# Kernel tuning notes

Hardware: AMD Instinct MI355X
Metric: run time of the kernel (lower is better)

The kernel has to match this reference:

```python
"""Hybrid autoregressive decoder trunk of DEPTH post-norm (DeepNorm) layers.

Each layer is one mixer sub-layer made of three parallel head groups that all read
the same layer input (the previous layer's LayerNorm output):
  A: gated short convolution (width-3 depthwise, LFM2/Hymba style), 1/4 of mixing width
  B: sliding-window (128) grouped-query attention with learned per-head sinks, NoPE, 1/2
  C: Griffin RG-LRU after a width-4 causal depthwise conv, 1/4
One combined input projection produces every branch input and a SiLU gate path per branch.
Each branch output is RMS-normalised, multiplied by SiLU(gate), concatenated over head groups
and sent through one output projection; then x <- LayerNorm(alpha * x + out).

Inputs : x (BATCH, SEQ, D_MODEL) float32; per-layer parameters stacked on a leading DEPTH axis.
Output : (BATCH, SEQ, D_MODEL).
"""
import jax
import jax.numpy as jnp
from jax import lax
import numpy as np

D_MODEL = 4096
BATCH = 4
SEQ = 2048
DEPTH = 4

W_A = D_MODEL // 4
W_B = D_MODEL // 2
W_C = D_MODEL // 4
D_MIX = W_A + W_B + W_C
HEAD_DIM = 64
N_Q_HEADS = W_B // HEAD_DIM
KV_GROUP = 8
N_KV_HEADS = N_Q_HEADS // KV_GROUP
KV_W = N_KV_HEADS * HEAD_DIM
WINDOW = 128
BLOCK = 128
CONV_A = 3
CONV_C = 4
N_RG_HEADS = 8
RG_BLOCK = W_C // N_RG_HEADS
RG_C = 8.0
IN_W = 4 * W_A + (W_B + 2 * KV_W + W_B) + 2 * W_C
DEEPNORM_ALPHA = (2.0 * DEPTH) ** 0.25
DEEPNORM_BETA = (8.0 * DEPTH) ** -0.25
LN_EPS = 1e-5
RMS_EPS = 1e-6
NEG_INF = -1e30


def layer_norm(x, g, b):
    xf = x.astype(jnp.float32)
    mu = xf.mean(-1, keepdims=True)
    var = jnp.mean(jnp.square(xf - mu), -1, keepdims=True)
    y = (xf - mu) * lax.rsqrt(var + LN_EPS) * g.astype(jnp.float32) + b.astype(jnp.float32)
    return y.astype(x.dtype)


def rms_norm(x, g):
    xf = x.astype(jnp.float32)
    y = xf * lax.rsqrt(jnp.mean(xf * xf, -1, keepdims=True) + RMS_EPS) * g.astype(jnp.float32)
    return y.astype(x.dtype)


def causal_depthwise_conv(u, w):
    K = w.shape[0]
    S = u.shape[1]
    up = jnp.pad(u, ((0, 0), (K - 1, 0), (0, 0)))
    y = up[:, 0:S] * w[0]
    for k in range(1, K):
        y = y + up[:, k:k + S] * w[k]
    return y


def sliding_window_attention(q, k, v, sinks):
    B, S = q.shape[0], q.shape[1]
    nb = S // BLOCK
    qb = q.reshape(B, nb, BLOCK, N_KV_HEADS, KV_GROUP, HEAD_DIM)

    def with_prev(t):
        tb = t.reshape(B, nb, BLOCK, N_KV_HEADS, HEAD_DIM)
        prev = jnp.pad(tb, ((0, 0), (1, 0), (0, 0), (0, 0), (0, 0)))[:, :-1]
        return jnp.concatenate([prev, tb], axis=2)

    kk = with_prev(k)
    vv = with_prev(v)
    s = jnp.einsum("bnqhgd,bnkhd->bnhgqk", qb, kk).astype(jnp.float32) * (HEAD_DIM ** -0.5)
    qi = jnp.arange(BLOCK)[:, None]
    kj = jnp.arange(2 * BLOCK)[None, :]
    dist = qi + BLOCK - kj
    band = (dist >= 0) & (dist < WINDOW)
    blk = jnp.arange(nb)[:, None, None]
    valid = band[None] & ((blk > 0) | (kj[None] >= BLOCK))
    s = jnp.where(valid[None, :, None, None], s, NEG_INF)
    sink = sinks.astype(jnp.float32).reshape(N_KV_HEADS, KV_GROUP)[None, None, :, :, None, None]
    m = jnp.maximum(s.max(-1, keepdims=True), sink)
    p = jnp.exp(s - m)
    p = p / (p.sum(-1, keepdims=True) + jnp.exp(sink - m))
    o = jnp.einsum("bnhgqk,bnkhd->bnqhgd", p.astype(v.dtype), vv)
    return o.reshape(B, S, N_Q_HEADS * HEAD_DIM)


def rg_lru(xc, w_r, b_r, w_i, b_i, lam):
    B, S, _ = xc.shape
    xh = xc.reshape(B, S, N_RG_HEADS, RG_BLOCK)
    r = jax.nn.sigmoid(jnp.einsum("bshi,hij->bshj", xh, w_r).reshape(B, S, W_C) + b_r)
    i = jax.nn.sigmoid(jnp.einsum("bshi,hij->bshj", xh, w_i).reshape(B, S, W_C) + b_i)
    log_a = RG_C * r.astype(jnp.float32) * jax.nn.log_sigmoid(lam.astype(jnp.float32))
    a = jnp.exp(log_a)
    u = jnp.sqrt(-jnp.expm1(2.0 * log_a)) * (i * xc).astype(jnp.float32)

    def combine(c1, c2):
        a1, b1 = c1
        a2, b2 = c2
        return a1 * a2, a2 * b1 + b2

    _, hs = lax.associative_scan(combine, (a, u), axis=1)
    return hs.astype(xc.dtype)


def hybrid_layer(x, w_in, conv_a_w, sinks, conv_c_w, conv_c_b, gate_r_w, gate_r_b,
                 gate_i_w, gate_i_b, rg_lambda, norm_a, norm_b, norm_c, w_out, ln_g, ln_b):
    B, S, _ = x.shape
    h = jnp.einsum("bsd,de->bse", x, w_in)
    sizes = [W_A, W_A, W_A, W_A, W_B, KV_W, KV_W, W_B, W_C, W_C]
    offs = np.cumsum(sizes)[:-1].tolist()
    a_b, a_c, a_x, a_g, q, k, v, b_g, c_x, c_g = jnp.split(h, offs, axis=-1)
    y_a = a_b * causal_depthwise_conv(a_c * a_x, conv_a_w)
    y_b = sliding_window_attention(q.reshape(B, S, N_Q_HEADS, HEAD_DIM),
                                   k.reshape(B, S, N_KV_HEADS, HEAD_DIM),
                                   v.reshape(B, S, N_KV_HEADS, HEAD_DIM), sinks)
    xc = causal_depthwise_conv(c_x, conv_c_w) + conv_c_b
    y_c = rg_lru(xc, gate_r_w, gate_r_b, gate_i_w, gate_i_b, rg_lambda)
    mix = jnp.concatenate([rms_norm(y_a, norm_a) * jax.nn.silu(a_g),
                           rms_norm(y_b, norm_b) * jax.nn.silu(b_g),
                           rms_norm(y_c, norm_c) * jax.nn.silu(c_g)], axis=-1)
    out = jnp.einsum("bse,ed->bsd", mix, w_out)
    return layer_norm(DEEPNORM_ALPHA * x + out, ln_g, ln_b)


def setup_inputs(seed: int = 0) -> dict:
    key = jax.random.key(seed)
    ks = jax.random.split(key, 20)
    f32 = jnp.float32
    x = jax.random.normal(ks[0], (BATCH, SEQ, D_MODEL), f32)
    w_in = jax.random.normal(ks[1], (DEPTH, D_MODEL, IN_W), f32) * D_MODEL ** -0.5
    conv_a_w = jax.random.normal(ks[2], (DEPTH, CONV_A, W_A), f32) * CONV_A ** -0.5
    sinks = jax.random.normal(ks[3], (DEPTH, N_Q_HEADS), f32) * 0.5
    conv_c_w = jax.random.normal(ks[4], (DEPTH, CONV_C, W_C), f32) * CONV_C ** -0.5
    conv_c_b = jax.random.normal(ks[5], (DEPTH, W_C), f32) * 0.01
    gate_r_w = jax.random.normal(ks[6], (DEPTH, N_RG_HEADS, RG_BLOCK, RG_BLOCK), f32) * RG_BLOCK ** -0.5
    gate_r_b = jax.random.normal(ks[7], (DEPTH, W_C), f32) * 0.01
    gate_i_w = jax.random.normal(ks[8], (DEPTH, N_RG_HEADS, RG_BLOCK, RG_BLOCK), f32) * RG_BLOCK ** -0.5
    gate_i_b = jax.random.normal(ks[9], (DEPTH, W_C), f32) * 0.01
    a_pow_c = jax.random.uniform(ks[10], (DEPTH, W_C), f32, minval=0.9, maxval=0.999)
    a0 = a_pow_c ** (1.0 / RG_C)
    rg_lambda = jnp.log(a0) - jnp.log1p(-a0)
    norm_a = 1.0 + 0.01 * jax.random.normal(ks[11], (DEPTH, W_A), f32)
    norm_b = 1.0 + 0.01 * jax.random.normal(ks[12], (DEPTH, W_B), f32)
    norm_c = 1.0 + 0.01 * jax.random.normal(ks[13], (DEPTH, W_C), f32)
    w_out = jax.random.normal(ks[14], (DEPTH, D_MIX, D_MODEL), f32) * (D_MIX ** -0.5) * DEEPNORM_BETA
    ln_g = 1.0 + 0.01 * jax.random.normal(ks[15], (DEPTH, D_MODEL), f32)
    ln_b = 0.01 * jax.random.normal(ks[16], (DEPTH, D_MODEL), f32)
    return {"x": x, "w_in": w_in, "conv_a_w": conv_a_w, "sinks": sinks,
            "conv_c_w": conv_c_w, "conv_c_b": conv_c_b,
            "gate_r_w": gate_r_w, "gate_r_b": gate_r_b,
            "gate_i_w": gate_i_w, "gate_i_b": gate_i_b, "rg_lambda": rg_lambda,
            "norm_a": norm_a, "norm_b": norm_b, "norm_c": norm_c,
            "w_out": w_out, "ln_g": ln_g, "ln_b": ln_b}


def reference(x, w_in, conv_a_w, sinks, conv_c_w, conv_c_b, gate_r_w, gate_r_b,
              gate_i_w, gate_i_b, rg_lambda, norm_a, norm_b, norm_c, w_out, ln_g, ln_b):
    for l in range(DEPTH):
        x = hybrid_layer(x, w_in[l], conv_a_w[l], sinks[l], conv_c_w[l], conv_c_b[l],
                         gate_r_w[l], gate_r_b[l], gate_i_w[l], gate_i_b[l], rg_lambda[l],
                         norm_a[l], norm_b[l], norm_c[l], w_out[l], ln_g[l], ln_b[l])
    return x
```

## Files before the change

### kernel.hip

```cpp
#include <hip/hip_runtime.h>
#include <cstdio>
#include <cstdint>
namespace pg8 {
#define PG8_LAS __attribute__((address_space(3)))
typedef unsigned short bf16_t;
typedef short bf16x8 __attribute__((ext_vector_type(8)));
typedef float f32x4 __attribute__((ext_vector_type(4)));
typedef float f32x2 __attribute__((ext_vector_type(2)));
typedef unsigned u32x4 __attribute__((ext_vector_type(4)));
constexpr int BM = 256, BK = 64, HALF = 128, HTB = HALF * BK * 2  , STAGE_BYTES = 8 * HTB, NXCD = 8, WGM = 8;

__host__ __device__ __forceinline__ int lds_byte(int r, int c) { const int st = (r >> 4) * 2 + (c >> 5), rr = r & 15, cc = c & 31, ob = rr * 64 + cc * 2; return st * 1024 + (ob ^ (((ob >> 9) & 1) << 5)); }
__host__ __device__ __forceinline__ void stage_rc(int b, int& R, int& C) { const int st = b / 1024, sb = b % 1024, swz = sb ^ (((sb >> 9) & 1) << 5); R = (st >> 1) * 16 + swz / 64; C = (st & 1) * 32 + (swz % 64) / 2; }
__host__ __device__ __forceinline__ int perm32(int rho) { const int n = rho >> 4, i = rho & 15; return 8 * (i >> 2) + 4 * n + (i & 3); }

struct Unit { int pm, pn; };
struct Gemm { const bf16_t* A; const bf16_t* Bt; int M, N, K, ld; };

struct StaticOrder {
    int nM, nN, nwg, G, c;
    __host__ __device__ void init(int M, int N, int G_, int c_) { nM = M / BM; nN = N / BM; nwg = nM * nN; G = G_; c = c_; }
    __host__ __device__ bool next(int i, Unit& u) const {
        const long L = (long)i * G + c; if (L >= nwg) return false;
        int wgid = (int)L; { const int q = nwg / NXCD, r = nwg % NXCD, xcd = wgid % NXCD, off = wgid / NXCD; wgid = (xcd < r ? xcd * (q + 1) : r * (q + 1) + (xcd - r) * q) + off; }
// ... 162 lines not shown
        const char* nA = has_next ? (const char*)g.A + (size_t)nxt.pm * tstep : cA; const char* nB = has_next ? (const char*)g.Bt + (size_t)nxt.pn * tstep : cB;
        for (int t = 0; t < nt; t += 2) {
            const bool last = (t == nt - 2);
            const char* a1 = cA + (size_t)(t + 1) * kstep;
            const char* a2 = last ? nA : cA + (size_t)(t + 2) * kstep; const char* b2 = last ? nB : cB + (size_t)(t + 2) * kstep;
            const char* a3 = a2 + kstep; const char* b3 = b2 + kstep;
            if (last && has_next) S.a_ready(nxt);
            if constexpr (Epi::KSCALE) { if (t == Epi::KS1 || t == Epi::KS2) E.kscale(acc, ui, t == Epi::KS1 ? 0 : 1, wr, fr, lds); }
            if constexpr (SP2) {
            PG8_LDB(B0, 0, 0); PG8_LDB(B1, 0, 1); PG8_SCHED; PG8_LDA(At, 0, 0); PG8_STAGE(PG8_SA(1, 1), a1 + hstep, voffA);
            PG8_WAIT_V(8); PG8_WAIT_L(0); PG8_BAR; PG8_MMA(0, 0, At, B0); PG8_MMA(0, 1, At, B1); PG8_BAR; PG8_SCHED;
            PG8_LDA(At, 0, 1); PG8_STAGE(PG8_SB(0, 0), b2, voffB); PG8_STAGE(PG8_SB(0, 1), b2 + hstep, voffB); PG8_STAGE(PG8_SA(0, 0), a2, voffA);
            PG8_WAIT_V(8); PG8_WAIT_L(0); PG8_BAR; PG8_MMA(1, 0, At, B0); PG8_MMA(1, 1, At, B1); PG8_BAR; PG8_SCHED;
            PG8_LDB(B0, 1, 0); PG8_LDB(B1, 1, 1); PG8_SCHED; PG8_LDA(At, 1, 0); PG8_STAGE(PG8_SA(0, 1), a2 + hstep, voffA);
            PG8_WAIT_V(8); PG8_WAIT_L(0); PG8_BAR; PG8_MMA(0, 0, At, B0); PG8_MMA(0, 1, At, B1); PG8_BAR; PG8_SCHED;
            PG8_LDA(At, 1, 1); PG8_STAGE(PG8_SB(1, 0), b3, voffB); PG8_STAGE(PG8_SB(1, 1), b3 + hstep, voffB); PG8_STAGE(PG8_SA(1, 0), a3, voffA);
            PG8_WAIT_V(8); PG8_WAIT_L(0); PG8_BAR; PG8_MMA(1, 0, At, B0); PG8_MMA(1, 1, At, B1); PG8_BAR; PG8_SCHED;
            } else {
            PG8_LDB(B0, 0, 0); PG8_SCHED; PG8_LDA(At, 0, 0); PG8_STAGE(PG8_SA(1, 1), a1 + hstep, voffA);
            PG8_WAIT_L(8); PG8_BAR; PG8_WAIT_L(0); PG8_MMA(0, 0, At, B0); PG8_BAR; PG8_SCHED;
            PG8_LDB(B1, 0, 1); PG8_STAGE(PG8_SB(0, 0), b2, voffB);
            PG8_BAR; PG8_WAIT_L(0); PG8_MMA(0, 1, At, B1); PG8_BAR;
            PG8_LDA(At, 0, 1); PG8_STAGE(PG8_SA(0, 0), a2, voffA);
            PG8_BAR; PG8_WAIT_L(0); PG8_MMA(1, 0, At, B0); PG8_BAR; PG8_SCHED;
            PG8_STAGE(PG8_SB(0, 1), b2 + hstep, voffB);
            PG8_WAIT_V(6); PG8_BAR; PG8_MMA(1, 1, At, B1); PG8_BAR;
            PG8_LDB(B0, 1, 0); PG8_SCHED; PG8_LDA(At, 1, 0); PG8_STAGE(PG8_SA(0, 1), a2 + hstep, voffA);
            PG8_WAIT_L(8); PG8_BAR; PG8_WAIT_L(0); PG8_MMA(0, 0, At, B0); PG8_BAR; PG8_SCHED;
            PG8_LDB(B1, 1, 1); PG8_STAGE(PG8_SB(1, 0), b3, voffB);
            PG8_BAR; PG8_WAIT_L(0); PG8_MMA(0, 1, At, B1); PG8_BAR;
            PG8_LDA(At, 1, 1); PG8_STAGE(PG8_SA(1, 0), a3, voffA);
            PG8_BAR; PG8_WAIT_L(0); PG8_MMA(1, 0, At, B0); PG8_BAR; PG8_SCHED;
            PG8_STAGE(PG8_SB(1, 1), b3 + hstep, voffB);
            PG8_WAIT_V(6); PG8_BAR; PG8_MMA(1, 1, At, B1); PG8_BAR;
            }
        }
        if constexpr (ALIGN_EPI) { if (wr == 0) PG8_BAR; }
        if constexpr (!Epi::AFTER_DRAIN) { E(acc, cur, wr, wc, fr, fq, ui, lds); S.done(cur); }
        if (!has_next) break;
#pragma unroll
        for (int a = 0; a < 2; ++a)
#pragma unroll
            for (int b = 0; b < 2; ++b)
#pragma unroll
                for (int m = 0; m < 4; ++m)
#pragma unroll
                    for (int n = 0; n < 2; ++n) acc[a][b][m][n] = (f32x4){0.f, 0.f, 0.f, 0.f};
        cur = nxt; cA = nA; cB = nB; ++ui;
        if constexpr (ALIGN_EPI) { if (wr == 1) PG8_BAR; }
    }
    PG8_WAIT_V(0);
    if constexpr (!ALIGN_EPI) { if (wr == 0) PG8_BAR; }
    PG8_BAR;
    if constexpr (Epi::AFTER_DRAIN) { E.fused(acc, cur, wr, wc, fr, fq, lds, wid, lane); S.done(cur); }
#undef PG8_SA
#undef PG8_SB
#undef PG8_STAGE
#undef PG8_LDA
#undef PG8_LDB
#undef PG8_MMA
#undef PG8_WAIT_V
#undef PG8_WAIT_L
#undef PG8_BAR
#undef PG8_SCHED
}
}

typedef unsigned short bf16;
typedef unsigned v4u __attribute__((ext_vector_type(4)));
typedef unsigned v2u __attribute__((ext_vector_type(2)));
typedef float f32x4 __attribute__((ext_vector_type(4)));
constexpr int DM = 4096, NB = 4, SEQ = 2048, M = NB * SEQ, DEPTH = 4;
constexpr int WA = 1024, WB = 2048, WC = 1024, DMIX = 4096, HD = 64, NQH = 32, KVG = 8, NKV = 4;
constexpr int INW = 10752;
constexpr int LDK = 4096 + 64;
constexpr int OFF_AB = 0, OFF_AC = 1024, OFF_AX = 2048, OFF_AG = 3072, OFF_Q = 4096, OFF_K = 6144, OFF_V = 6400, OFF_BG = 6656, OFF_CX = 8704, OFF_CG = 9728;
constexpr int MIX_C = 0, MIX_B = 1024, MIX_A = 3072;
constexpr size_t CTL_SS = 65536;
constexpr size_t CTL_BYTES = 3u << 20, CTL_GR = 2u << 20;
constexpr size_t WS_WG = 8u << 20;
constexpr size_t CTL_GV = CTL_SS + (size_t)DEPTH * 2 * M * 8, CTL_BV = CTL_GV + (size_t)DEPTH * INW * 8, CTL_ST = CTL_BV + (size_t)DEPTH * INW * 8;
static_assert(CTL_ST + (size_t)DEPTH * M * 2 * 8 <= CTL_GR, "CTL map");
typedef unsigned long long fx_t;
constexpr size_t CTL_Q = 4096;
constexpr float ALPHA = 1.6817928305074290861f;
constexpr float LN_EPS = 1e-5f, RMS_EPS = 1e-6f;
constexpr size_t MiB = 1u << 20;
constexpr size_t WS_CTL = 0, WS_WIN = 16 * MiB, WS_WOUT = 360 * MiB, WS_XB = 492 * MiB, WS_H = 558 * MiB, WS_MIX = 726 * MiB, WS_Y = 792 * MiB, WS_END = 920 * MiB;
constexpr size_t WIN_L = (size_t)INW * LDK, WOUT_L = (size_t)DM * LDK;

__device__ __forceinline__ unsigned f2bf(float f) { unsigned u = __builtin_bit_cast(unsigned, f); return (u + 0x7fffu + ((u >> 16) & 1u)) >> 16; }
__device__ __forceinline__ unsigned pk2(float lo, float hi) { return f2bf(lo) | (f2bf(hi) << 16); }
__device__ __forceinline__ float bf2f(unsigned short b) { return __builtin_bit_cast(float, (unsigned)b << 16); }
__device__ __forceinline__ float bflo(unsigned w) { return __builtin_bit_cast(float, w << 16); }
__device__ __forceinline__ float bfhi(unsigned w) { return __builtin_bit_cast(float, w & 0xffff0000u); }
__device__ __forceinline__ float wave_sum(float v) {
#pragma unroll
    for (int o = 1; o < 64; o <<= 1) v += __shfl_xor(v, o);
    return v;
}
__device__ __forceinline__ float wave_max(float v) {
#pragma unroll
    for (int o = 1; o < 64; o <<= 1) v = fmaxf(v, __shfl_xor(v, o));
    return v;
}
__device__ __forceinline__ float silu(float x) { return x * __builtin_amdgcn_rcpf(1.f + __builtin_amdgcn_exp2f(x * -1.44269504088896341f)); }
__device__ __forceinline__ float sigmoidf(float x) { return 1.f / (1.f + __expf(-x)); }
#define LDS_WAIT() asm volatile("s_waitcnt lgkmcnt(0)" ::: "memory")

static_assert(WS_WIN + DEPTH * WIN_L * 2 <= WS_WOUT && WS_WOUT + DEPTH * WOUT_L * 2 <= WS_XB && WS_XB + (size_t)M * LDK * 2 <= WS_H && WS_H + (size_t)M * INW * 2 <= WS_MIX && WS_MIX + (size_t)M * LDK * 2 <= WS_Y && WS_Y + (size_t)M * DM * 4 <= WS_END, "workspace map");
#define XB_TMO      128
#define XB_XCNT(j)  (256  + 64 * (j))
#define XB_XSUB(j)  (1280 + 64 * (j))
#define XB_XGEN(j)  (2304 + 64 * (j))
#define XB_TOP      3328
#define XB_TOPGEN   3392
#define XCD_BAR_WORDS 3456
#define XB_SPIN_CAP (1u << 18)
#define LAS __attribute__((address_space(3)))

__device__ __forceinline__ unsigned xb_ld(unsigned* p)              { return __hip_atomic_load(p, __ATOMIC_RELAXED, __HIP_MEMORY_SCOPE_AGENT); }
__device__ __forceinline__ unsigned xb_add(unsigned* p, unsigned v) { return __hip_atomic_fetch_add(p, v, __ATOMIC_RELAXED, __HIP_MEMORY_SCOPE_AGENT); }
__device__ __forceinline__ unsigned xb_xcc_id() { return (unsigned)__builtin_amdgcn_s_getreg((3 << 11) | 20) & 0xFu; }
#define XB_SPIN(cond, bar) do { unsigned _sp = 0; while (cond) { __builtin_amdgcn_s_sleep(1); \
    if ((++_sp & 255u) == 0u) { if (xb_ld(&(bar)[XB_TMO])) break; if (_sp > XB_SPIN_CAP) { atomicAdd(&(bar)[XB_TMO], 1u); break; } } } } while (0)

struct XcdBarrier {
    unsigned* bar; unsigned x;
    volatile LAS unsigned* st;
};

__device__ __forceinline__ XcdBarrier xcd_barrier_post(unsigned* bar, volatile LAS unsigned* st) {
    XcdBarrier b; b.bar = bar; b.x = xb_xcc_id(); b.st = st;
    if (threadIdx.x == 0) (void)xb_add(&bar[XB_XCNT(b.x)], 1u);
    return b;
}
__device__ __forceinline__ void xcd_barrier_complete(unsigned* bar, unsigned x, unsigned& nloc, unsigned& nx) {
    const unsigned G = gridDim.x * gridDim.y * gridDim.z;
    unsigned sum, cnt, mine, sp = 0u;
    for (;;) {
        sum = 0u; cnt = 0u; mine = 0u;
#pragma unroll
        for (unsigned j = 0; j < 16; ++j) { const unsigned c = xb_ld(&bar[XB_XCNT(j)]); sum += c; cnt += (c > 0u) ? 1u : 0u; mine = (j == x) ? c : mine; }
        if (sum == G) break;
        __builtin_amdgcn_s_sleep(1);
        if ((++sp & 255u) == 0u) { if (xb_ld(&bar[XB_TMO])) break; if (sp > XB_SPIN_CAP) { atomicAdd(&bar[XB_TMO], 1u); break; } }
    }
    nloc = mine > 0u ? mine : 1u; nx = cnt > 0u ? cnt : 1u;
}

__device__ __forceinline__ void xcd_barrier(const XcdBarrier& b) {
    asm volatile("s_waitcnt vmcnt(0)" ::: "memory");
    __syncthreads();
    if (threadIdx.x == 0) {
        unsigned* bar = b.bar;
        __builtin_amdgcn_s_waitcnt(0);
        unsigned nloc = b.st[0], nx = b.st[1];
        if (nloc == 0u) { xcd_barrier_complete(bar, b.x, nloc, nx); b.st[0] = nloc; b.st[1] = nx; }
        const unsigned old = xb_add(&bar[XB_XSUB(b.x)], 1u);
        const unsigned gen = old / nloc;
        if (old + 1u == (gen + 1u) * nloc) {
            __builtin_amdgcn_fence(__ATOMIC_RELEASE, "agent");
            asm volatile("s_waitcnt vmcnt(0)" ::: "memory");
            const unsigned og = xb_add(&bar[XB_TOP], 1u);
            const unsigned tg = og / nx;
            if (og + 1u == (tg + 1u) * nx) xb_add(&bar[XB_TOPGEN], 1u);
// ... 274 lines not shown
    { const size_t tbq = T0 + wave * (RG_TOK / 8);
#pragma unroll
      for (int i = 0; i < RG_TOK / 8; ++i) gwv[i] = *(const unsigned*)(h + (tbq + i) * INW + OFF_CG + hd * 128 + 2 * lane); }
    if (lg == 0) { unsigned long long* gp = gran + ((((size_t)b * 8 + hd) * 16 + c) * 128 + chl) * 2;
        __hip_atomic_store(gp, ((unsigned long long)epoch << 32) | __builtin_bit_cast(unsigned, Prun), __ATOMIC_RELAXED, __HIP_MEMORY_SCOPE_AGENT);
        __hip_atomic_store(gp + 1, ((unsigned long long)epoch << 32) | __builtin_bit_cast(unsigned, Hrun), __ATOMIC_RELAXED, __HIP_MEMORY_SCOPE_AGENT); }
    if (tid < 128) {
        const unsigned long long* gq = gran + (((size_t)b * 8 + hd) * 16 * 128 + tid) * 2;
        float Av[15], Hv[15]; unsigned spins = 0;
        for (;;) { bool ok = true;
#pragma unroll
            for (int cp = 0; cp < 15; ++cp) { Av[cp] = 1.f; Hv[cp] = 0.f;
                if (cp < c) { const unsigned long long xa = __hip_atomic_load(gq + cp * 256, __ATOMIC_RELAXED, __HIP_MEMORY_SCOPE_AGENT), xh = __hip_atomic_load(gq + cp * 256 + 1, __ATOMIC_RELAXED, __HIP_MEMORY_SCOPE_AGENT);
                    ok = ok && ((unsigned)(xa >> 32) == epoch) && ((unsigned)(xh >> 32) == epoch); Av[cp] = __builtin_bit_cast(float, (unsigned)xa); Hv[cp] = __builtin_bit_cast(float, (unsigned)xh); } }
            if (ok) break;
            if (++spins > 40000u) { __hip_atomic_store(tmo, 1u, __ATOMIC_RELAXED, __HIP_MEMORY_SCOPE_AGENT); break; }
            __builtin_amdgcn_s_sleep(2); }
        float carry = 0.f;
#pragma unroll
        for (int cp = 0; cp < 15; ++cp) if (cp < c) carry = Av[cp] * carry + Hv[cp];
        ((LAS float*)(lds + RG_CARRY_OFF))[tid] = carry;
    }
    __syncthreads();
    {
        const float n0 = nrm[hd * 128 + 2 * lane], n1 = nrm[hd * 128 + 2 * lane + 1];
        const float c0 = ((const LAS float*)(lds + RG_CARRY_OFF))[2 * lane], c1 = ((const LAS float*)(lds + RG_CARRY_OFF))[2 * lane + 1];
        const size_t tb = T0 + wave * (RG_TOK / 8);
        float ssq[RG_TOK / 8];
#pragma unroll
        for (int i = 0; i < RG_TOK / 8; ++i) { const int row = wave * (RG_TOK / 8) + i;
            const v2u hw = *(const LAS v2u*)(lds + RG_HP_OFF + row * RG_HP_ROW + 8 * lane);
            const float y0 = bflo(hw.x) + bfhi(hw.x) * c0, y1 = bflo(hw.y) + bfhi(hw.y) * c1;
            ssq[i] = y0 * y0 + y1 * y1;
            *(unsigned*)(mix + (tb + i) * LDK + MIX_C + hd * 128 + 2 * lane) = cvtpk(y0 * n0 * silu(bflo(gwv[i])), y1 * n1 * silu(bfhi(gwv[i]))); }
#pragma unroll
        for (int st = 0; st < 4; ++st) { const int hm = 8 >> st, bit = 1 << st;
            const bool up = (lane & bit) != 0;
#pragma unroll
            for (int k = 0; k < hm; ++k) { const float mine = up ? ssq[k + hm] : ssq[k], other = up ? ssq[k] : ssq[k + hm]; ssq[k] = mine + __shfl_xor(other, bit); } }
        float tot = ssq[0]; tot += __shfl_xor(tot, 16); tot += __shfl_xor(tot, 32);
        if (lane < 16) { const int row = 8 * (lane & 1) + 4 * ((lane >> 1) & 1) + 2 * ((lane >> 2) & 1) + ((lane >> 3) & 1); pg8::fx_add(ssc + tb + row, tot); }
    }
    __syncthreads();
}
__device__ __forceinline__ void final_ln_token(const bf16* __restrict__ yb, const fx_t* __restrict__ st, const float* __restrict__ g, const float* __restrict__ bta, float* __restrict__ xo, int t, int lane) {
    const float s = pg8::fx_get(st + 2 * (size_t)t), q = pg8::fx_get(st + 2 * (size_t)t + 1);
    const float mean = s * (1.f / DM), rstd = rsqrtf(fmaxf(q * (1.f / DM) - mean * mean, 0.f) + LN_EPS);
#pragma unroll
    for (int j = 0; j < 8; ++j) { const int cc = 8 * (lane + 64 * j);
        const v4u hw = *(const v4u*)(yb + (size_t)t * LDK + cc);
        const f32x4 g0 = *(const f32x4*)(g + cc), g1 = *(const f32x4*)(g + cc + 4), b0 = *(const f32x4*)(bta + cc), b1 = *(const f32x4*)(bta + cc + 4);
        f32x4 o0, o1;
        o0[0] = (bflo(hw[0]) - mean) * rstd * g0[0] + b0[0]; o0[1] = (bfhi(hw[0]) - mean) * rstd * g0[1] + b0[1];
        o0[2] = (bflo(hw[1]) - mean) * rstd * g0[2] + b0[2]; o0[3] = (bfhi(hw[1]) - mean) * rstd * g0[3] + b0[3];
        o1[0] = (bflo(hw[2]) - mean) * rstd * g1[0] + b1[0]; o1[1] = (bfhi(hw[2]) - mean) * rstd * g1[1] + b1[1];
        o1[2] = (bflo(hw[3]) - mean) * rstd * g1[2] + b1[2]; o1[3] = (bfhi(hw[3]) - mean) * rstd * g1[3] + b1[3];
        __builtin_nontemporal_store(o0, (f32x4*)(xo + (size_t)t * DM + cc)); __builtin_nontemporal_store(o1, (f32x4*)(xo + (size_t)t * DM + cc + 4)); }
}

struct Args { const float* in[17]; float* out; unsigned char* ws; };
#define KA_AS __attribute__((address_space(4)))
#define AIN(k) (*(const float* const KA_AS*)(ka_ + 8 * (k)))
#define AOUT (*(float* const KA_AS*)(ka_ + 8 * 17))
#define AWS (*(unsigned char* const KA_AS*)(ka_ + 8 * 18))
#define TZ_INIT() const KA_AS unsigned char* ka_ = (const KA_AS unsigned char*)__builtin_amdgcn_kernarg_segment_ptr(); asm volatile("" : "+s"(ka_)); int lz = l_; asm volatile("" : "+s"(lz)); const int l = lz; (void)l; int tz = threadIdx.x; asm volatile("" : "+v"(tz)); const int tid = tz, lane = tz & 63, wave = __builtin_amdgcn_readfirstlane(tz >> 6); const int G = gridDim.x, gw = blockIdx.x * NWAVES + wave, NGW = G * NWAVES; (void)tid; (void)lane; (void)gw; (void)NGW
__global__ void __launch_bounds__(NTHR, 2) fwd(Args args) {
    extern __shared__ __attribute__((aligned(16))) unsigned char lds_raw[];
    LAS unsigned char* lds = (LAS unsigned char*)lds_raw;
    volatile LAS unsigned* MISC = (volatile LAS unsigned*)(lds + LDS_MISC);
    for (int u = threadIdx.x; u < (LDS_BYTES - 131072) / 4; u += NTHR) ((LAS unsigned*)(lds + 131072))[u] = 0u;
    __syncthreads();
    (void)xcd_barrier_post((unsigned*)(args.ws + WS_CTL) + 4096, MISC + 8);
#define GRID_BARRIER() do { XcdBarrier b_; b_.bar = (unsigned*)(args.ws + WS_CTL) + 4096; b_.x = xb_xcc_id(); b_.st = (volatile LAS unsigned*)(lds + LDS_MISC) + 8; xcd_barrier(b_); } while (0)
#define WSP(T, off) ((T*)(AWS + (off)))

    {
        const int l_ = 0; TZ_INIT();
        LAS float* scr = (LAS float*)(lds + wave * 16384);
        for (int ll = 0; ll < DEPTH; ++ll) convert_layer(AIN(1), AIN(14), AIN(15), AIN(16), AWS, ll, scr, gw, NGW, lane);
        for (int it = gw; it < DEPTH * 2 * 8 * 2; it += NGW) {
            const int nb = it & 1, hd = (it >> 1) & 7, gate = (it >> 4) & 1, ll = it >> 5;
            convert_task<false, false>(AIN(gate ? 8 : 6) + ((size_t)ll * 8 + hd) * 128 * 128, WSP(bf16, WS_WG) + (((size_t)ll * 2 + gate) * 8 + hd) * 128 * 128, 128, 128, scr, nb, 0, 2, lane, nullptr, nullptr, nullptr, nullptr); }
        const float* x = AIN(0); bf16* xb = WSP(bf16, WS_XB);
        for (size_t i = (size_t)blockIdx.x * NTHR + tid; i < (size_t)M * DM / 8; i += (size_t)G * NTHR) {
            const f32x4 a = ((const f32x4*)x)[2 * i], b = ((const f32x4*)x)[2 * i + 1];
            v4u o; o.x = pk2(a[0], a[1]); o.y = pk2(a[2], a[3]); o.z = pk2(b[0], b[1]); o.w = pk2(b[2], b[3]);
            const size_t row = i / (DM / 8), cc = i % (DM / 8);
            *(v4u*)(xb + row * LDK + 8 * cc) = o; }
    }
    GRID_BARRIER();
    for (int l_ = 0; l_ < DEPTH; ++l_) {
#define GEMM1_TABLES(S_) do { const fx_t* stp = WSP(fx_t, WS_CTL + CTL_ST) + (size_t)(l > 0 ? l - 1 : 0) * M * 2; const fx_t* Gv = WSP(fx_t, WS_CTL + CTL_GV) + (size_t)l * INW; const fx_t* Bvv = WSP(fx_t, WS_CTL + CTL_BV) + (size_t)l * INW; \
            _Pragma("unroll") for (int i = 0; i < 6; ++i) { pg8::Unit u; if ((S_).next(i, u)) { \
                if (tid < 256) { float mu = 0.f, rs = 1.f; \
                    if (l > 0) { const float s = pg8::fx_get(stp + 2 * (size_t)(u.pm * 256 + tid)), q = pg8::fx_get(stp + 2 * (size_t)(u.pm * 256 + tid) + 1); mu = s * (1.f / DM); rs = rsqrtf(fmaxf(q * (1.f / DM) - mu * mu, 0.f) + LN_EPS); } \
                    ((LAS pg8::f32x2*)(lds + pg8::TBL_ROW))[i * 256 + tid] = (pg8::f32x2){mu, rs}; } \
                else { const int cidx = u.pn * 256 + tid - 256; float gg = 0.f, bb = 0.f; if (l > 0) { gg = pg8::fx_get(Gv + cidx); bb = pg8::fx_get(Bvv + cidx); } \
                    ((LAS pg8::f32x2*)(lds + pg8::TBL_COL))[i * 256 + tid - 256] = (pg8::f32x2){gg, bb}; } } } } while (0)
        { TZ_INIT();
          pg8::Gemm g; g.A = WSP(bf16, WS_XB); g.Bt = WSP(bf16, WS_WIN) + (size_t)l * WIN_L; g.M = M; g.N = INW - 512; g.K = DM; g.ld = LDK; pg8::EpiBf16LN E; E.O = WSP(bf16, WS_H); E.ldc = INW; E.pad = 0;
          pg8::StaticOrder S; S.init(M, INW - 512, G, (int)blockIdx.x);
          auto pre = [&]() { GEMM1_TABLES(S); };
          pg8::gemm_phase<pg8::EpiBf16LN, pg8::StaticOrder, true, true>(lds, g, S, E, tid, pre); }
        GRID_BARRIER();
        { TZ_INIT();
          pg8::Gemm g; g.A = WSP(bf16, WS_XB); g.Bt = WSP(bf16, WS_WIN) + (size_t)l * WIN_L; g.M = M; g.N = INW; g.K = DM; g.ld = LDK; pg8::EpiBf16LN E; E.O = WSP(bf16, WS_H); E.ldc = INW; E.pad = 0;
          pg8::OneUnit S; { const int bx = (int)blockIdx.x, x = bx & 7, idx = bx >> 3; S.has = (bx < 64) ? 1 : 0; S.pm = 4 * x + (idx >> 1); S.pn = (INW / 256 - 2) + (idx & 1); }
          if (S.has) { auto pre = [&]() { GEMM1_TABLES(S); }; pg8::gemm_phase<pg8::EpiBf16LN, pg8::OneUnit, false, true>(lds, g, S, E, tid, pre); } }
#define Q_NEXT() do { if (tid == 0) *qw = __hip_atomic_fetch_add(qctr, 1u, __ATOMIC_RELAXED, __HIP_MEMORY_SCOPE_AGENT); __syncthreads(); tk = (int)__builtin_amdgcn_readfirstlane((int)*qw); __syncthreads(); } while (0)
        { TZ_INIT();
          unsigned* qctr = WSP(unsigned, WS_CTL + CTL_Q) + 64 * l; LAS unsigned* qw = (LAS unsigned*)(lds + LDS_MISC) + 16; int tk;
          fx_t* ssb = WSP(fx_t, WS_CTL + CTL_SS) + (size_t)(2 * l) * M;
          Q_NEXT();
          while (tk < 256) { attn_unit(WSP(bf16, WS_H), AIN(3) + (size_t)l * NQH, AIN(12) + (size_t)l * WB, WSP(bf16, WS_MIX), ssb, lds, tk, tid); Q_NEXT(); } }
        { TZ_INIT();
          unsigned* qctr = WSP(unsigned, WS_CTL + CTL_Q) + 64 * l; LAS unsigned* qw = (LAS unsigned*)(lds + LDS_MISC) + 16; int tk = (int)__builtin_amdgcn_readfirstlane((int)*qw);
          fx_t* ssc = WSP(fx_t, WS_CTL + CTL_SS) + (size_t)(2 * l + 1) * M;
          while (tk < 512) { const int r = tk - 256;
              rg_unit(WSP(bf16, WS_H), AIN(4) + (size_t)l * 4 * WC, AIN(5) + (size_t)l * WC, WSP(bf16, WS_WG) + (size_t)l * 2 * 8 * 128 * 128, AIN(7) + (size_t)l * WC, AIN(9) + (size_t)l * WC,
                      AIN(10) + (size_t)l * WC, AIN(13) + (size_t)l * WC, WSP(bf16, WS_MIX), ssc, WSP(unsigned long long, WS_CTL + CTL_GR), WSP(unsigned, WS_CTL) + 8, (unsigned)(l + 1), lds, r >> 4, r & 3, (r >> 2) & 3, tid);
              Q_NEXT(); } }
        { TZ_INIT();
          unsigned* qctr = WSP(unsigned, WS_CTL + CTL_Q) + 64 * l; LAS unsigned* qw = (LAS unsigned*)(lds + LDS_MISC) + 16; int tk = (int)__builtin_amdgcn_readfirstlane((int)*qw);
          while (tk < 768) { const int t0 = 32 * (tk - 512) + 4 * wave;
              branch_a_pair(WSP(bf16, WS_H), AIN(2) + (size_t)l * 3 * WA, AIN(11) + (size_t)l * WA, WSP(bf16, WS_MIX), t0, lane);
              branch_a_pair(WSP(bf16, WS_H), AIN(2) + (size_t)l * 3 * WA, AIN(11) + (size_t)l * WA, WSP(bf16, WS_MIX), t0 + 2, lane);
              Q_NEXT(); } }
        GRID_BARRIER();
        { TZ_INIT();
          fx_t* ssc = WSP(fx_t, WS_CTL + CTL_SS) + (size_t)(2 * l + 1) * M;
          for (int r = blockIdx.x; r < 256; r += G)
              rg_unit(WSP(bf16, WS_H), AIN(4) + (size_t)l * 4 * WC, AIN(5) + (size_t)l * WC, WSP(bf16, WS_WG) + (size_t)l * 2 * 8 * 128 * 128, AIN(7) + (size_t)l * WC, AIN(9) + (size_t)l * WC,
                      AIN(10) + (size_t)l * WC, AIN(13) + (size_t)l * WC, WSP(bf16, WS_MIX), ssc, WSP(unsigned long long, WS_CTL + CTL_GR), WSP(unsigned, WS_CTL) + 8, (unsigned)(l + 1), lds, r >> 4, 4 + (r & 3), (r >> 2) & 3, tid); }
        GRID_BARRIER();
        { TZ_INIT();
          pg8::Gemm g; g.A = WSP(bf16, WS_MIX); g.Bt = WSP(bf16, WS_WOUT) + (size_t)l * WOUT_L; g.M = M; g.N = DM; g.K = DMIX; g.ld = LDK;
          pg8::EpiResLN E; E.Yb = WSP(bf16, WS_XB); const float* lng = AIN(15) + (size_t)(l > 0 ? l - 1 : 0) * DM; const float* lnb = AIN(16) + (size_t)(l > 0 ? l - 1 : 0) * DM;
          E.st = WSP(fx_t, WS_CTL + CTL_ST) + (size_t)l * M * 2; E.alpha = ALPHA; E.ldb = LDK;
          pg8::StaticOrder S; S.init(M, DM, G, (int)blockIdx.x);
          auto pre = [&]() { const fx_t* ssb = WSP(fx_t, WS_CTL + CTL_SS) + (size_t)(2 * l) * M; const fx_t* ssc = ssb + M; const fx_t* stp = WSP(fx_t, WS_CTL + CTL_ST) + (size_t)(l > 0 ? l - 1 : 0) * M * 2;
            pg8::Unit u; if (S.next(wave >> 2, u)) { const int grow = u.pm * 256 + (tid & 255);
                const float rb = rsqrtf(pg8::fx_get(ssb + grow) * (1.f / WB) + RMS_EPS), rc = rsqrtf(pg8::fx_get(ssc + grow) * (1.f / WC) + RMS_EPS); float mu = 0.f, rs = 1.f;
                if (l > 0) { const float s = pg8::fx_get(stp + 2 * (size_t)grow), q = pg8::fx_get(stp + 2 * (size_t)grow + 1); mu = s * (1.f / DM); rs = rsqrtf(fmaxf(q * (1.f / DM) - mu * mu, 0.f) + LN_EPS); }
                ((LAS pg8::f32x4*)(lds + pg8::TBL_ROW))[tid] = (pg8::f32x4){rc / rb, rb, mu, rs};
                float gg = 1.f, bb = 0.f; if (l > 0) { gg = lng[u.pn * 256 + (tid & 255)]; bb = lnb[u.pn * 256 + (tid & 255)]; }
                ((LAS pg8::f32x2*)(lds + pg8::TBL_COL))[tid] = (pg8::f32x2){gg, bb}; } };
          pg8::gemm_phase<pg8::EpiResLN, pg8::StaticOrder, true, true>(lds, g, S, E, tid, pre); }
        GRID_BARRIER();
    }
    { const int l_ = DEPTH - 1; TZ_INIT();
      for (int t = gw; t < M; t += NGW) final_ln_token(WSP(bf16, WS_XB), WSP(fx_t, WS_CTL + CTL_ST) + (size_t)l * M * 2, AIN(15) + (size_t)l * DM, AIN(16) + (size_t)l * DM, AOUT, t, lane); }
}

extern "C" void kernel_launch(void* const* d_in, const int* in_sizes, int n_in, void* d_out, int out_size, void* d_ws, size_t ws_size, hipStream_t stream) {
    static int grid = 0;
    if (grid == 0) {
        if (n_in != 17 || in_sizes[0] != M * DM || out_size != M * DM || ws_size < WS_END) { fprintf(stderr, "kernel_launch: unexpected shapes/workspace (n_in %d, ws %zu)\n", n_in, ws_size); grid = -1; return; }
        int dev = 0, cus = 0, per_cu = 0;
        if (hipGetDevice(&dev) != hipSuccess || hipDeviceGetAttribute(&cus, hipDeviceAttributeMultiprocessorCount, dev) != hipSuccess) { grid = -1; return; }
        if (hipFuncSetAttribute((const void*)fwd, hipFuncAttributeMaxDynamicSharedMemorySize, LDS_BYTES) != hipSuccess) { fprintf(stderr, "kernel_launch: hipFuncSetAttribute failed\n"); grid = -1; return; }
        if (hipOccupancyMaxActiveBlocksPerMultiprocessor(&per_cu, (const void*)fwd, NTHR, LDS_BYTES) != hipSuccess || per_cu < 1) fprintf(stderr, "kernel_launch: occupancy query reports %d\n", per_cu);
        (void)hipGetLastError();
        grid = cus > 0 ? cus : 256;
        if (grid < 256) { fprintf(stderr, "kernel_launch: this kernel's unit tables assume at least 256 workgroups (one per CU of a 256-CU device); found %d CUs: nothing launched\n", grid); grid = -1; return; }
    }
    if (grid < 0) return;
    (void)hipMemsetAsync((char*)d_ws + WS_CTL, 0, CTL_BYTES, stream);
    Args a{};
    for (int i = 0; i < 17; ++i) a.in[i] = (const float*)d_in[i];
    a.out = (float*)d_out; a.ws = (unsigned char*)d_ws;
    hipLaunchKernelGGL(fwd, dim3(grid), dim3(NTHR), LDS_BYTES, stream, a);
}
```

Before: 4.057 ms.

## Replace grid barrier before second RG-LRU phase with per-tile readiness flags

The tail GEMM1 tiles that produce the RG-LRU inputs now publish a per-tile ready counter after a release fence. The second RG-LRU phase pulls work from the shared atomic queue and spin-waits only on the flag for the tile it needs, instead of waiting at a full grid barrier, so it can overlap with the remaining branch work. The initial fp32-to-bf16 input conversion is also unrolled four ways with nontemporal loads. The fine-grained flags add spin-wait overhead and a timeout path, and correctness depends on the flag indexing and memory ordering being right.

```diff
diff --git a/kernel.hip b/kernel.hip
--- a/kernel.hip
+++ b/kernel.hip
@@ -268,6 +268,7 @@
 constexpr size_t CTL_GV = CTL_SS + (size_t)DEPTH * 2 * M * 8, CTL_BV = CTL_GV + (size_t)DEPTH * INW * 8, CTL_ST = CTL_BV + (size_t)DEPTH * INW * 8;
 static_assert(CTL_ST + (size_t)DEPTH * M * 2 * 8 <= CTL_GR, "CTL map");
 typedef unsigned long long fx_t;
+constexpr size_t CTL_RF = 8192;
 constexpr size_t CTL_Q = 4096;
 constexpr float ALPHA = 1.6817928305074290861f;
 constexpr float LN_EPS = 1e-5f, RMS_EPS = 1e-6f;
@@ -708,11 +709,16 @@
             const int nb = it & 1, hd = (it >> 1) & 7, gate = (it >> 4) & 1, ll = it >> 5;
             convert_task<false, false>(AIN(gate ? 8 : 6) + ((size_t)ll * 8 + hd) * 128 * 128, WSP(bf16, WS_WG) + (((size_t)ll * 2 + gate) * 8 + hd) * 128 * 128, 128, 128, scr, nb, 0, 2, lane, nullptr, nullptr, nullptr, nullptr); }
         const float* x = AIN(0); bf16* xb = WSP(bf16, WS_XB);
-        for (size_t i = (size_t)blockIdx.x * NTHR + tid; i < (size_t)M * DM / 8; i += (size_t)G * NTHR) {
-            const f32x4 a = ((const f32x4*)x)[2 * i], b = ((const f32x4*)x)[2 * i + 1];
-            v4u o; o.x = pk2(a[0], a[1]); o.y = pk2(a[2], a[3]); o.z = pk2(b[0], b[1]); o.w = pk2(b[2], b[3]);
-            const size_t row = i / (DM / 8), cc = i % (DM / 8);
-            *(v4u*)(xb + row * LDK + 8 * cc) = o; }
+        { const size_t total = (size_t)M * DM / 8, S = (size_t)G * NTHR;
+          for (size_t i = (size_t)blockIdx.x * NTHR + tid; i < total; i += 4 * S) {
+            f32x4 a[4], b[4];
+#pragma unroll
+            for (int u = 0; u < 4; ++u) { const size_t iu = i + u * S; if (iu < total) { a[u] = __builtin_nontemporal_load((const f32x4*)x + 2 * iu); b[u] = __builtin_nontemporal_load((const f32x4*)x + 2 * iu + 1); } }
+#pragma unroll
+            for (int u = 0; u < 4; ++u) { const size_t iu = i + u * S; if (iu < total) {
+                v4u o; o.x = pk2(a[u][0], a[u][1]); o.y = pk2(a[u][2], a[u][3]); o.z = pk2(b[u][0], b[u][1]); o.w = pk2(b[u][2], b[u][3]);
+                const size_t row = iu / (DM / 8), cc = iu % (DM / 8);
+                *(v4u*)(xb + row * LDK + 8 * cc) = o; } } } }
     }
     GRID_BARRIER();
     for (int l_ = 0; l_ < DEPTH; ++l_) {
@@ -732,7 +738,10 @@
         { TZ_INIT();
           pg8::Gemm g; g.A = WSP(bf16, WS_XB); g.Bt = WSP(bf16, WS_WIN) + (size_t)l * WIN_L; g.M = M; g.N = INW; g.K = DM; g.ld = LDK; pg8::EpiBf16LN E; E.O = WSP(bf16, WS_H); E.ldc = INW; E.pad = 0;
           pg8::OneUnit S; { const int bx = (int)blockIdx.x, x = bx & 7, idx = bx >> 3; S.has = (bx < 64) ? 1 : 0; S.pm = 4 * x + (idx >> 1); S.pn = (INW / 256 - 2) + (idx & 1); }
-          if (S.has) { auto pre = [&]() { GEMM1_TABLES(S); }; pg8::gemm_phase<pg8::EpiBf16LN, pg8::OneUnit, false, true>(lds, g, S, E, tid, pre); } }
+          if (S.has) { auto pre = [&]() { GEMM1_TABLES(S); }; pg8::gemm_phase<pg8::EpiBf16LN, pg8::OneUnit, false, true>(lds, g, S, E, tid, pre);
+              VM_WAIT(); __syncthreads();
+              if (tid == 0) { __builtin_amdgcn_fence(__ATOMIC_RELEASE, "agent"); VM_WAIT();
+                  __hip_atomic_fetch_add(WSP(unsigned, WS_CTL + CTL_RF) + 64 * l + S.pm * 2 + (S.pn - (INW / 256 - 2)), 1u, __ATOMIC_RELAXED, __HIP_MEMORY_SCOPE_AGENT); } } }
 #define Q_NEXT() do { if (tid == 0) *qw = __hip_atomic_fetch_add(qctr, 1u, __ATOMIC_RELAXED, __HIP_MEMORY_SCOPE_AGENT); __syncthreads(); tk = (int)__builtin_amdgcn_readfirstlane((int)*qw); __syncthreads(); } while (0)
         { TZ_INIT();
           unsigned* qctr = WSP(unsigned, WS_CTL + CTL_Q) + 64 * l; LAS unsigned* qw = (LAS unsigned*)(lds + LDS_MISC) + 16; int tk;
@@ -752,12 +761,17 @@
               branch_a_pair(WSP(bf16, WS_H), AIN(2) + (size_t)l * 3 * WA, AIN(11) + (size_t)l * WA, WSP(bf16, WS_MIX), t0, lane);
               branch_a_pair(WSP(bf16, WS_H), AIN(2) + (size_t)l * 3 * WA, AIN(11) + (size_t)l * WA, WSP(bf16, WS_MIX), t0 + 2, lane);
               Q_NEXT(); } }
-        GRID_BARRIER();
         { TZ_INIT();
+          unsigned* qctr = WSP(unsigned, WS_CTL + CTL_Q) + 64 * l; LAS unsigned* qw = (LAS unsigned*)(lds + LDS_MISC) + 16; int tk = (int)__builtin_amdgcn_readfirstlane((int)*qw);
           fx_t* ssc = WSP(fx_t, WS_CTL + CTL_SS) + (size_t)(2 * l + 1) * M;
-          for (int r = blockIdx.x; r < 256; r += G)
+          while (tk < 1024) { const int r = tk - 768; int tu = tid; asm volatile("" : "+v"(tu));
+              if (tid == 0) { unsigned* f = WSP(unsigned, WS_CTL + CTL_RF) + 64 * l + (8 * ((r >> 2) & 3) + (r >> 5)) * 2 + ((r & 3) >> 1); unsigned sp = 0u;
+                  while (__hip_atomic_load(f, __ATOMIC_RELAXED, __HIP_MEMORY_SCOPE_AGENT) == 0u) { __builtin_amdgcn_s_sleep(2); if (++sp > (1u << 20)) { __hip_atomic_store(WSP(unsigned, WS_CTL) + 8, 1u, __ATOMIC_RELAXED, __HIP_MEMORY_SCOPE_AGENT); break; } }
+                  __builtin_amdgcn_fence(__ATOMIC_ACQUIRE, "agent"); VM_WAIT(); }
+              __syncthreads();
               rg_unit(WSP(bf16, WS_H), AIN(4) + (size_t)l * 4 * WC, AIN(5) + (size_t)l * WC, WSP(bf16, WS_WG) + (size_t)l * 2 * 8 * 128 * 128, AIN(7) + (size_t)l * WC, AIN(9) + (size_t)l * WC,
-                      AIN(10) + (size_t)l * WC, AIN(13) + (size_t)l * WC, WSP(bf16, WS_MIX), ssc, WSP(unsigned long long, WS_CTL + CTL_GR), WSP(unsigned, WS_CTL) + 8, (unsigned)(l + 1), lds, r >> 4, 4 + (r & 3), (r >> 2) & 3, tid); }
+                      AIN(10) + (size_t)l * WC, AIN(13) + (size_t)l * WC, WSP(bf16, WS_MIX), ssc, WSP(unsigned long long, WS_CTL + CTL_GR), WSP(unsigned, WS_CTL) + 8, (unsigned)(l + 1), lds, r >> 4, 4 + (r & 3), (r >> 2) & 3, tu);
+              Q_NEXT(); } }
         GRID_BARRIER();
         { TZ_INIT();
           pg8::Gemm g; g.A = WSP(bf16, WS_MIX); g.Bt = WSP(bf16, WS_WOUT) + (size_t)l * WOUT_L; g.M = M; g.N = DM; g.K = DMIX; g.ld = LDK;
```

Result: no change. 4.049 ms (-0.2%).
